# Optimization experiments

Hardware: AMD Instinct MI355X
Metric: run time of the kernel (lower is better)

Reference implementation:

```python
"""Hybrid bidirectional encoder trunk: DEPTH pre-norm residual layers, each with one
parallel-head-group token mixer (differential attention | LongNet-style dilated
sliding-window attention | multi-head latent attention) followed by a gated MLP with
a centred depthwise convolution, then a final RMSNorm.

Inputs : x (BATCH, SEQ, D_MODEL) float32 plus per-layer parameters stacked on a
         leading DEPTH axis.
Output : (BATCH, SEQ, D_MODEL).
"""
import math
import jax, jax.numpy as jnp
from jax import lax
import numpy as np

D_MODEL = 1024
BATCH = 16
SEQ = 2048
DEPTH = 4

D_MIX = D_MODEL
A_HEADS = 4
A_QK_DIM = 32
A_V_DIM = 64
B_HEADS = 4
B_DIM = 64
B_CONFIGS = ((128, 1), (512, 4), (2048, 16))
B_BLOCK = 64
C_HEADS = 8
C_NOPE = 64
C_ROPE = 32
C_V = 64
C_Q_RANK = 256
C_KV_RANK = 128
ROPE_BASE = 10000.0
D_FF = 2816
CONV_W = 3
Q_BLOCK = 128
EPS = 1e-6
NEG = -1e30

A_Q_COLS = A_HEADS * 2 * A_QK_DIM
A_K_COLS = A_HEADS * 2 * A_QK_DIM
A_V_COLS = A_HEADS * A_V_DIM
B_COLS = B_HEADS * B_DIM
IN_SPLITS = (A_Q_COLS, A_K_COLS, A_V_COLS, B_COLS, B_COLS, B_COLS,
             C_Q_RANK, C_KV_RANK, C_ROPE)
N_IN = sum(IN_SPLITS)


def _alibi_slopes():
    n = A_HEADS + B_HEADS
    s = (2.0 ** (-8.0 * np.arange(1, n + 1) / n)).astype(np.float32)
    return jnp.asarray(s[0::2]), jnp.asarray(s[1::2])


def _rmsnorm(x, g):
    xf = x.astype(jnp.float32)
    y = xf * lax.rsqrt(jnp.mean(xf * xf, axis=-1, keepdims=True) + EPS)
    return (y * g.astype(jnp.float32)).astype(x.dtype)


def _heads(t, n_heads):
    b, s, _ = t.shape
    return t.reshape(b, s, n_heads, -1).transpose(0, 2, 1, 3)


def _merge_heads(t):
    b, h, s, d = t.shape
    return t.transpose(0, 2, 1, 3).reshape(b, s, h * d)


def _rope(t, cos, sin):
    half = t.shape[-1] // 2
    t1 = t[..., :half].astype(jnp.float32)
    t2 = t[..., half:].astype(jnp.float32)
    return jnp.concatenate([t1 * cos - t2 * sin, t2 * cos + t1 * sin], axis=-1).astype(t.dtype)


def _sweep_queries(block_fn, qs):
    b, h, s, _ = qs[0].shape
    nq = s // Q_BLOCK
    blocks = tuple(q.reshape(b, h, nq, Q_BLOCK, q.shape[-1]).transpose(2, 0, 1, 3, 4) for q in qs)
    out = lax.map(lambda a: block_fn(a[0], *a[1]), (jnp.arange(nq), blocks))
    return out.transpose(1, 2, 0, 3, 4).reshape(b, h, s, -1)


def _diff_attention(q1, q2, k1, k2, v, lam, slopes):
    s_len = k1.shape[2]
    scale = A_QK_DIM ** -0.5
    kpos = jnp.arange(s_len)

    def block(i, qb1, qb2):
        qpos = i * Q_BLOCK + jnp.arange(Q_BLOCK)
        dist = jnp.abs(qpos[:, None] - kpos[None, :]).astype(jnp.float32)
        bias = -slopes[:, None, None] * dist
        s1 = jnp.einsum('bhqd,bhkd->bhqk', qb1, k1).astype(jnp.float32) * scale + bias
        s2 = jnp.einsum('bhqd,bhkd->bhqk', qb2, k2).astype(jnp.float32) * scale + bias
        p = jax.nn.softmax(s1, axis=-1) - lam * jax.nn.softmax(s2, axis=-1)
        return jnp.einsum('bhqk,bhkd->bhqd', p.astype(v.dtype), v)

    return _sweep_queries(block, (q1, q2))


def _dilated_branch(q, k, v, window, dil, slopes):
    """Each query t attends to t + dil*j, |j| <= window/(2*dil), keys gathered by stride.
    Returns the branch output (B,H,S,D) and its log softmax denominator (B,H,S)."""
    b, h, s_len, d = q.shape
    half = window // (2 * dil)
    L = s_len // dil
    nb = -(-L // B_BLOCK)
    lp = nb * B_BLOCK
    scale = d ** -0.5

    def to_sub(t):
        t = t.reshape(b, h, L, dil, d).transpose(0, 1, 3, 2, 4)
        return jnp.pad(t, ((0, 0), (0, 0), (0, 0), (0, lp - L), (0, 0)))

    def band(t):
        tb = t.reshape(b, h, dil, nb, B_BLOCK, d)
        tb = jnp.pad(tb, ((0, 0), (0, 0), (0, 0), (1, 1), (0, 0), (0, 0)))
        return jnp.concatenate([tb[:, :, :, :-2], tb[:, :, :, 1:-1], tb[:, :, :, 2:]], axis=4)

    qb = to_sub(q).reshape(b, h, dil, nb, B_BLOCK, d)
    kb = band(to_sub(k))
    vb = band(to_sub(v))
    sc = jnp.einsum('bhrnqd,bhrnkd->bhrnqk', qb, kb).astype(jnp.float32) * scale
    a_idx = jnp.arange(B_BLOCK)
    c_idx = jnp.arange(3 * B_BLOCK)
    rel = c_idx[None, :] - B_BLOCK - a_idx[:, None]
    kidx = (jnp.arange(nb)[:, None, None] - 1) * B_BLOCK + c_idx[None, None, :]
    valid = (jnp.abs(rel) <= half)[None] & (kidx >= 0) & (kidx < L)
    dist = (dil * jnp.abs(rel)).astype(jnp.float32)
    bias = -slopes[:, None, None, None, None] * dist
    sc = jnp.where(valid, sc + bias, NEG)
    m = jnp.max(sc, axis=-1, keepdims=True)
    p = jnp.exp(sc - m)
    den = jnp.sum(p, axis=-1, keepdims=True)
    o = jnp.einsum('bhrnqk,bhrnkd->bhrnqd', (p / den).astype(v.dtype), vb)
    lse = (m + jnp.log(den))[..., 0]
    o = o.reshape(b, h, dil, lp, d)[:, :, :, :L].transpose(0, 1, 3, 2, 4).reshape(b, h, s_len, d)
    lse = lse.reshape(b, h, dil, lp)[:, :, :, :L].transpose(0, 1, 3, 2).reshape(b, h, s_len)
    return o, lse


def _dilated_attention(q, k, v, slopes):
    outs, lses = [], []
    for window, dil in B_CONFIGS:
        o, lse = _dilated_branch(q, k, v, window, dil, slopes)
        outs.append(o)
        lses.append(lse)
    w = jax.nn.softmax(jnp.stack(lses, axis=0), axis=0)
    o = jnp.sum(w[..., None] * jnp.stack(outs, axis=0).astype(jnp.float32), axis=0)
    return o.astype(q.dtype)


def _mla_attention(q_nope, q_rope, k_nope, k_rope, v):
    scale = (C_NOPE + C_ROPE) ** -0.5

    def block(i, qn, qr):
        s = (jnp.einsum('bhqd,bhkd->bhqk', qn, k_nope)
             + jnp.einsum('bhqr,bkr->bhqk', qr, k_rope)).astype(jnp.float32) * scale
        p = jax.nn.softmax(s, axis=-1)
        return jnp.einsum('bhqk,bhkd->bhqd', p.astype(v.dtype), v)

    return _sweep_queries(block, (q_nope, q_rope))


def setup_inputs(seed: int = 0) -> dict:
    key = jax.random.key(seed)
    ks = jax.random.split(key, 20)
    f32 = jnp.float32

    def nrm(k, shape, scale):
        return jax.random.normal(k, shape, f32) * scale

    def gain(k, shape):
        return 1.0 + 0.01 * jax.random.normal(k, shape, f32)

    return {
        "x": jax.random.normal(ks[0], (BATCH, SEQ, D_MODEL), f32),
        "w_in": nrm(ks[1], (DEPTH, D_MODEL, N_IN), D_MODEL ** -0.5),
        "g_attn": gain(ks[2], (DEPTH, D_MODEL)),
        "a_lq1": nrm(ks[3], (DEPTH, A_QK_DIM), 0.1),
        "a_lk1": nrm(ks[4], (DEPTH, A_QK_DIM), 0.1),
        "a_lq2": nrm(ks[5], (DEPTH, A_QK_DIM), 0.1),
        "a_lk2": nrm(ks[6], (DEPTH, A_QK_DIM), 0.1),
        "a_subln": gain(ks[7], (DEPTH, A_V_DIM)),
        "c_g_q": gain(ks[8], (DEPTH, C_Q_RANK)),
        "c_w_uq": nrm(ks[9], (DEPTH, C_Q_RANK, C_HEADS * (C_NOPE + C_ROPE)), C_Q_RANK ** -0.5),
        "c_g_kv": gain(ks[10], (DEPTH, C_KV_RANK)),
        "c_w_ukv": nrm(ks[11], (DEPTH, C_KV_RANK, C_HEADS * (C_NOPE + C_V)), C_KV_RANK ** -0.5),
        "w_out": nrm(ks[12], (DEPTH, D_MIX, D_MODEL), D_MIX ** -0.5),
        "g_ffn": gain(ks[13], (DEPTH, D_MODEL)),
        "w_up": nrm(ks[14], (DEPTH, D_MODEL, 2 * D_FF), D_MODEL ** -0.5),
        "conv_w": nrm(ks[15], (DEPTH, CONV_W, 2 * D_FF), CONV_W ** -0.5),
        "conv_b": nrm(ks[16], (DEPTH, 2 * D_FF), 0.01),
        "w_down": nrm(ks[17], (DEPTH, D_FF, D_MODEL), D_FF ** -0.5),
        "g_final": gain(ks[18], (D_MODEL,)),
    }


def reference(x, w_in, g_attn, a_lq1, a_lk1, a_lq2, a_lk2, a_subln, c_g_q, c_w_uq,
              c_g_kv, c_w_ukv, w_out, g_ffn, w_up, conv_w, conv_b, w_down, g_final):
    b, s_len, _ = x.shape
    slopes_a, slopes_b = _alibi_slopes()
    pos = jnp.arange(s_len, dtype=jnp.float32)
    inv_freq = ROPE_BASE ** (-jnp.arange(0, C_ROPE, 2, dtype=jnp.float32) / C_ROPE)
    ang = pos[:, None] * inv_freq[None, :]
    cos, sin = jnp.cos(ang), jnp.sin(ang)
    split_idx = [int(i) for i in np.cumsum(IN_SPLITS)[:-1]]

    for l in range(DEPTH):
        h = _rmsnorm(x, g_attn[l])
        proj = h @ w_in[l]
        a_q, a_k, a_v, b_q, b_k, b_v, c_q, c_kv, c_kr = jnp.split(proj, split_idx, axis=-1)

        a_q = a_q.reshape(b, s_len, A_HEADS, 2, A_QK_DIM).transpose(0, 2, 3, 1, 4)
        a_k = a_k.reshape(b, s_len, A_HEADS, 2, A_QK_DIM).transpose(0, 2, 3, 1, 4)
        lam_init = 0.8 - 0.6 * math.exp(-0.3 * l)
        lam = (jnp.exp(jnp.sum(a_lq1[l].astype(jnp.float32) * a_lk1[l].astype(jnp.float32)))
               - jnp.exp(jnp.sum(a_lq2[l].astype(jnp.float32) * a_lk2[l].astype(jnp.float32)))
               + lam_init)
        a_o = _diff_attention(a_q[:, :, 0], a_q[:, :, 1], a_k[:, :, 0], a_k[:, :, 1],
                              _heads(a_v, A_HEADS), lam, slopes_a)
        a_o = _rmsnorm(a_o, a_subln[l]) * (1.0 - lam_init)
        a_out = _merge_heads(a_o)

        b_o = _dilated_attention(_heads(b_q, B_HEADS), _heads(b_k, B_HEADS),
                                 _heads(b_v, B_HEADS), slopes_b)
        b_out = _merge_heads(b_o)

        cq = _rmsnorm(c_q, c_g_q[l]) @ c_w_uq[l]
        cq = cq.reshape(b, s_len, C_HEADS, C_NOPE + C_ROPE)
        q_nope = cq[..., :C_NOPE].transpose(0, 2, 1, 3)
        q_rope = _rope(cq[..., C_NOPE:], cos[:, None, :], sin[:, None, :]).transpose(0, 2, 1, 3)
        ckv = (_rmsnorm(c_kv, c_g_kv[l]) @ c_w_ukv[l]).reshape(b, s_len, C_HEADS, C_NOPE + C_V)
        k_nope = ckv[..., :C_NOPE].transpose(0, 2, 1, 3)
        c_v = ckv[..., C_NOPE:].transpose(0, 2, 1, 3)
        k_rope = _rope(c_kr, cos, sin)
        c_out = _merge_heads(_mla_attention(q_nope, q_rope, k_nope, k_rope, c_v))

        mix = jnp.concatenate([a_out, b_out, c_out], axis=-1)
        x = x + mix @ w_out[l]

        h = _rmsnorm(x, g_ffn[l])
        u = h @ w_up[l]
        up = jnp.pad(u, ((0, 0), (1, 1), (0, 0)))
        cw = conv_w[l]
        u = up[:, :-2] * cw[0] + up[:, 1:-1] * cw[1] + up[:, 2:] * cw[2] + conv_b[l]
        gate, val = u[..., :D_FF], u[..., D_FF:]
        x = x + (jax.nn.silu(gate) * val) @ w_down[l]

    return _rmsnorm(x, g_final)
```

## Files before the change

kernel.hip:

```cpp
#include <hip/hip_runtime.h>
#include <hip/hip_cooperative_groups.h>
#include <cstdint>
#include <cstdio>
namespace cg = cooperative_groups;

#define LAS __attribute__((address_space(3)))
typedef unsigned short bf16_t;
typedef short bf16x8 __attribute__((ext_vector_type(8)));
typedef short s16x4 __attribute__((ext_vector_type(4)));
typedef float f32x4 __attribute__((ext_vector_type(4)));
typedef float f32x2 __attribute__((ext_vector_type(2)));
typedef float f32x16 __attribute__((ext_vector_type(16)));
typedef unsigned u32x4 __attribute__((ext_vector_type(4)));
typedef unsigned u32x2 __attribute__((ext_vector_type(2)));
typedef __bf16 bf16x2_t __attribute__((ext_vector_type(2)));

constexpr int T_TOK = 32768, SEQ = 2048, DM = 1024, DEPTH = 4;
constexpr int NPROJ = 2048, NIN = 1952, DFF = 2816, NUP = 5632;
constexpr int NCQ = 768, NCKV = 1024;
constexpr float EPS = 1e-6f;
constexpr float LOG2E = 1.4426950408889634f;

constexpr size_t MiB = 1u << 20;
constexpr size_t WS_BAR = 0, WS_BAR_BYTES = 16384;
constexpr size_t WS_LAM = 512 * 1024;
constexpr size_t WS_COS = 576 * 1024, WS_SIN = 704 * 1024;
constexpr size_t WS_W = 1 * MiB;
constexpr size_t W_IN = 0, W_OUT = W_IN + (size_t)NPROJ * DM * 2, W_UP = W_OUT + (size_t)DM * DM * 2, W_DOWN = W_UP + (size_t)NUP * DM * 2,
                 W_UQ = W_DOWN + (size_t)DM * DFF * 2, W_UKV = W_UQ + (size_t)NCQ * 256 * 2, W_LAYER = W_UKV + (size_t)NCKV * 128 * 2;
static_assert(W_LAYER * DEPTH <= 93 * MiB, "weights");
constexpr size_t WS_XB = 94 * MiB, WS_PROJ = 158 * MiB, WS_CQ = 286 * MiB, WS_CKV = 334 * MiB, WS_MIX = 398 * MiB;
constexpr size_t WS_SSQA = 462 * MiB, WS_SSQB = 464 * MiB, WS_SSQQ = 466 * MiB, WS_SSQKV = 467 * MiB, WS_END = 468 * MiB;
constexpr size_t WS_ACT = 158 * MiB, WS_UBND = 334 * MiB;
static_assert(WS_ACT + (size_t)T_TOK * DFF * 2 <= WS_UBND && WS_UBND + (size_t)512 * 4 * NUP * 2 <= WS_MIX, "overlay");

constexpr int LDS_BYTES = 147456;
#ifndef MK_SKIP
#define MK_SKIP 0
#endif
#ifndef MK_DUP_PRO
#define MK_DUP_PRO 1
#endif
#ifndef MK_DUP_SYNC
#define MK_DUP_SYNC 1
#endif
#ifndef MK_DUP_MLA
#define MK_DUP_MLA 1
#endif
#ifndef MK_DUP_BAR
#define MK_DUP_BAR 1
#endif
#ifndef MK_DUP_UP
#define MK_DUP_UP 1
#endif
#ifndef MK_DUP_IN
#define MK_DUP_IN 1
#endif
#ifndef MK_DUP_AB
#define MK_DUP_AB 1
#endif
#ifndef MK_DUP_C
#define MK_DUP_C 1
#endif

struct Params {
    const float* x; const float* w_in; const float* g_attn; const float* a_lq1; const float* a_lk1; const float* a_lq2; const float* a_lk2;
    const float* a_subln; const float* c_g_q; const float* c_w_uq; const float* c_g_kv; const float* c_w_ukv; const float* w_out; const float* g_ffn;
    const float* w_up; const float* conv_w; const float* conv_b; const float* w_down; const float* g_final;
    float* out; unsigned char* ws;
};

__device__ __forceinline__ unsigned cvtpk(float lo, float hi) { f32x2 v = {lo, hi}; bf16x2_t b = __builtin_convertvector(v, bf16x2_t); return __builtin_bit_cast(unsigned, b); }
__device__ __forceinline__ void st16_wt(void* p, u32x4 v) { *(u32x4*)p = v; }
__device__ __forceinline__ void st8_wt(void* p, u32x2 v) { *(u32x2*)p = v; }
__device__ __forceinline__ float bf2f(unsigned short b) { return __uint_as_float((unsigned)b << 16); }
__device__ __forceinline__ float wave_sum(float v) {
#pragma unroll
    for (int o = 1; o < 64; o <<= 1) v += __shfl_xor(v, o);
    return v;
}
__device__ __forceinline__ float ld_agent(const float* p) { return __hip_atomic_load(p, __ATOMIC_RELAXED, __HIP_MEMORY_SCOPE_AGENT); }
template <int NS> __device__ __forceinline__ float ssq_sum(const float* p) {
    float t = 0.f;
#pragma unroll
    for (int i = 0; i < NS / 4; ++i) { const f32x4 v = *(const f32x4*)(p + 4 * i); t += (v[0] + v[1]) + (v[2] + v[3]); }
    return t;
}
__device__ __forceinline__ float fast_exp2(float x) { return __builtin_amdgcn_exp2f(x); }
__device__ __forceinline__ float fast_rcp(float x) { return __builtin_amdgcn_rcpf(x); }

namespace pg8 {
constexpr int BM = 256, BK = 64, HALF = 128, HTB = HALF * BK * 2, STAGE_BYTES = 8 * HTB, NXCD = 8, WGM = 8;
__host__ __device__ __forceinline__ int lds_byte(int r, int c) { const int st = (r >> 4) * 2 + (c >> 5), rr = r & 15, cc = c & 31, ob = rr * 64 + cc * 2; return st * 1024 + (ob ^ (((ob >> 9) & 1) << 5)); }
__host__ __device__ __forceinline__ void stage_rc(int b, int& R, int& C) { const int st = b / 1024, sb = b % 1024, swz = sb ^ (((sb >> 9) & 1) << 5); R = (st >> 1) * 16 + swz / 64; C = (st & 1) * 32 + (swz % 64) / 2; }
__host__ __device__ __forceinline__ int perm32(int rho) { const int n = rho >> 4, i = rho & 15; return 8 * (i >> 2) + 4 * n + (i & 3); }
struct Unit { int pm, pn; };
struct Gemm { const bf16_t* A; const bf16_t* Bt; int M, N, K, lda; };
struct StaticOrder {
    int nM, nN, nwg, G, c;
    __device__ void init(int M, int N, int G_, int c_) { nM = M / BM; nN = N / BM; nwg = nM * nN; G = G_; c = c_; }
    __device__ bool next(int i, Unit& u) const {
        const long L = (long)i * G + c; if (L >= nwg) return false;
        int wgid = (int)L; { const int q = nwg / NXCD, r = nwg % NXCD, xcd = wgid % NXCD, off = wgid / NXCD; wgid = (xcd < r ? xcd * (q + 1) : r * (q + 1) + (xcd - r) * q) + off; }
        const int nig = WGM * nN, gid = wgid / nig, fm = gid * WGM, gsz = (nM - fm) < WGM ? (nM - fm) : WGM;
        u.pm = fm + ((wgid % nig) % gsz); u.pn = (wgid % nig) / gsz; return true;
    }
};

template <class Epi>
__device__ __forceinline__ void gemm_phase(LAS unsigned char* lds, const Gemm g, const Epi& E) {
    int tid = threadIdx.x; asm volatile("" : "+v"(tid));
    const int wid = __builtin_amdgcn_readfirstlane(tid >> 6), lane = tid & 63, wr = wid >> 2, wc = wid & 3, fr = lane & 15, fq = lane >> 4;
    int K = g.K, lda = g.lda; asm volatile("" : "+s"(K), "+s"(lda));
    const int nt = K / BK;
    StaticOrder S; S.init(g.M, g.N, (int)gridDim.x, (int)blockIdx.x);
    unsigned voffA[2], voffB[2];
// ... 182 lines not shown
        for (int ai = 0; ai < 2; ++ai) {
#pragma unroll
            for (int m = 0; m < 4; ++m) {
                const float rs = rsqrtf(ssq_sum<16>(ssqx + (size_t)(row0 + ai * 128 + m * 16) * 16) * (1.0f / DM) + EPS);
#pragma unroll
                for (int bj = 0; bj < 2; ++bj) { acc[ai][bj][m][0] = acc[ai][bj][m][0] * rs; acc[ai][bj][m][1] = acc[ai][bj][m][1] * rs; }
            }
            asm volatile("" ::: "memory");
            const int chunk = u.pm * 4 + ai * 2 + wr;
#pragma unroll
            for (int e = 0; e < 2; ++e) {
                const int m = e ? 3 : 0;
                const bool mine = e ? (fr >= 14) : (fr <= 1);
                const int slot = e ? (fr - 12) : fr;
                if (mine) {
#pragma unroll
                    for (int bj = 0; bj < 2; ++bj) {
                        const f32x4 v0 = acc[ai][bj][m][0], v1 = acc[ai][bj][m][1];
                        u32x4 w; w.x = cvtpk(v0[0], v0[1]); w.y = cvtpk(v0[2], v0[3]); w.z = cvtpk(v1[0], v1[1]); w.w = cvtpk(v1[2], v1[3]);
                        *(u32x4*)(UB + ((size_t)chunk * 4 + slot) * NUP + bj * DFF + gcol) = w;
                    }
                }
            }
            asm volatile("" ::: "memory");
#pragma unroll
            for (int n = 0; n < 2; ++n) {
                unsigned wpk[4][2]; float rlo[4];
#pragma unroll
                for (int i = 0; i < 4; ++i) {
                    const int cg_ = gcol + 4 * n + i, cv_ = cg_ + DFF;
                    const float g0 = cw[cg_], g1 = cw[NUP + cg_], g2 = cw[2 * NUP + cg_], gb = cb[cg_];
                    const float h0 = cw[cv_], h1 = cw[NUP + cv_], h2 = cw[2 * NUP + cv_], hb = cb[cv_];
                    float gt[4];
                    {
                        float pg[4], ng[4];
#pragma unroll
                        for (int m = 0; m < 4; ++m) { pg[m] = dpp_rot<0x121>(acc[ai][0][m][n][i]); ng[m] = dpp_rot<0x12F>(acc[ai][0][m][n][i]); }
#pragma unroll
                        for (int m = 0; m < 4; ++m) {
                            const float gp = (fr == 0) ? (m ? pg[m - 1] : 0.f) : pg[m], gn = (fr == 15) ? (m < 3 ? ng[m + 1] : 0.f) : ng[m];
                            const float t = g0 * gp + g1 * acc[ai][0][m][n][i] + g2 * gn + gb;
                            gt[m] = t * fast_rcp(1.f + fast_exp2(-LOG2E * t));
                        }
                    }
                    asm volatile("" : "+v"(gt[0]), "+v"(gt[1]), "+v"(gt[2]), "+v"(gt[3]));
                    {
                        float pv[4], nv[4];
#pragma unroll
                        for (int m = 0; m < 4; ++m) { pv[m] = dpp_rot<0x121>(acc[ai][1][m][n][i]); nv[m] = dpp_rot<0x12F>(acc[ai][1][m][n][i]); }
#pragma unroll
                        for (int m = 0; m < 4; ++m) {
                            const float vp = (fr == 0) ? (m ? pv[m - 1] : 0.f) : pv[m], vn = (fr == 15) ? (m < 3 ? nv[m + 1] : 0.f) : nv[m];
                            const float vl = h0 * vp + h1 * acc[ai][1][m][n][i] + h2 * vn + hb;
                            const float rv = gt[m] * vl;
                            if (i & 1) wpk[m][i >> 1] = cvtpk(rlo[m], rv); else rlo[m] = rv;
                        }
                    }
                    asm volatile("" ::: "memory");
                }
#pragma unroll
                for (int m = 0; m < 4; ++m) { u32x2 w; w.x = wpk[m][0]; w.y = wpk[m][1];
                    st8_wt(ACT + (size_t)(row0 + ai * 128 + m * 16) * DFF + gcol + 4 * n, w); }
                asm volatile("" ::: "memory");
            }
        }
    }
};

constexpr int AT_BUF = 20480, AT_V = 12288, AT_TAB = 3 * AT_BUF;
__device__ __forceinline__ float xmax(float a) { auto rr = __builtin_amdgcn_permlane32_swap(__float_as_uint(a), __float_as_uint(a), false, false); return fmaxf(__uint_as_float(rr[0]), __uint_as_float(rr[1])); }
__device__ __forceinline__ float xsum(float a) { auto rr = __builtin_amdgcn_permlane32_swap(__float_as_uint(a), __float_as_uint(a), false, false); return __uint_as_float(rr[0]) + __uint_as_float(rr[1]); }
typedef short v4i16_t __attribute__((ext_vector_type(4)));
__device__ __forceinline__ s16x4 vtr(const LAS unsigned char* p) { return __builtin_bit_cast(s16x4, __builtin_amdgcn_ds_read_tr16_b64_v4i16((LAS v4i16_t*)p)); }

template <int MODE, int NQ>
__device__ __forceinline__ void attn_unit(LAS unsigned char* lds, const Params& P, int layer, int b, int h, int qb) {
    constexpr int NMAP = (MODE == 1) ? 2 : 1, ND0 = (MODE == 0) ? 6 : (MODE == 1 ? 2 : 4), NC = NQ * NMAP, QROWS = 256 * NQ;
    int tid = threadIdx.x; asm volatile("" : "+v"(tid));
    const int lane = tid & 63, r32 = lane & 31, hi = lane >> 5, wave = __builtin_amdgcn_readfirstlane(tid >> 6);
    const bf16_t* proj = (const bf16_t*)(P.ws + WS_PROJ); const bf16_t* cq = (const bf16_t*)(P.ws + WS_CQ); const bf16_t* ckv = (const bf16_t*)(P.ws + WS_CKV);
    bf16_t* mix = (bf16_t*)(P.ws + WS_MIX);
    const size_t rowbase = (size_t)b * SEQ; const int q0 = qb * QROWS;
    const bf16_t *Qp, *Kp, *Vp; int qpitch, kpitch, vpitch, ocol; float c;
    if (MODE == 0) { Qp = cq + h * 96; qpitch = NCQ; Kp = ckv + h * 128; kpitch = NCKV; Vp = ckv + h * 128 + 64; vpitch = NCKV; ocol = 512 + h * 64; c = 0.10206207261596577f * LOG2E; }
    else if (MODE == 1) { Qp = proj + h * 64; qpitch = NPROJ; Kp = proj + 256 + h * 64; kpitch = NPROJ; Vp = proj + 512 + h * 64; vpitch = NPROJ; ocol = h * 64; c = 0.17677669529663687f * LOG2E; }
    else { Qp = proj + 768 + h * 64; qpitch = NPROJ; Kp = proj + 1024 + h * 64; kpitch = NPROJ; Vp = proj + 1280 + h * 64; vpitch = NPROJ; ocol = 256 + h * 64; c = 0.125f * LOG2E; }
    int kt0 = 0, kt1 = SEQ / 64;
    if (MODE == 2) { kt0 = (q0 - 1024) / 64; if (kt0 < 0) kt0 = 0; kt1 = (q0 + QROWS + 1024) / 64; if (kt1 > SEQ / 64) kt1 = SEQ / 64; }
    LAS float* tab = (LAS float*)(lds + AT_TAB);
    if (MODE != 0) {
        const float slope = (MODE == 1) ? exp2f(-(float)(2 * h + 1)) : exp2f(-(float)(2 * h + 2));
        for (int j = tid; j < 4096; j += 512) {
            const int d = (j > 2047) ? (j - 2047) : (2047 - j);
            float v = -slope * LOG2E * (float)d;
            if (MODE == 2) {
                const int mult = (d <= 64 ? 1 : 0) + (((d & 3) == 0 && d <= 256) ? 1 : 0) + (((d & 15) == 0 && d <= 1024) ? 1 : 0);
                v = (mult == 0) ? -1e30f : (mult == 1 ? v : (mult == 2 ? v + 1.0f : v + 1.5849625007211562f));
            }
            tab[j] = v;
        }
    }
    const int qpos0 = q0 + wave * (32 * NQ) + r32;
    bf16x8 qf[NC][ND0];
#pragma unroll
    for (int jq = 0; jq < NQ; ++jq) {
        const bf16_t* qrow = Qp + (rowbase + qpos0 + 32 * jq) * qpitch + hi * 8;
#pragma unroll
        for (int mp = 0; mp < NMAP; ++mp)
#pragma unroll
            for (int d0 = 0; d0 < ND0; ++d0) qf[jq * NMAP + mp][d0] = *(const bf16x8*)(qrow + mp * 32 + d0 * 16);
    }
    u32x4 kreg, kreg2 = (u32x4){0u, 0u, 0u, 0u}, vreg;
#define AT_GLOADK(kt) do { const size_t r_ = rowbase + (size_t)(kt) * 64; \
        kreg = *(const u32x4*)(Kp + (r_ + lane) * kpitch + wave * 8); \
        if (MODE == 0 && wave < 4) kreg2 = *(const u32x4*)(proj + (r_ + lane) * NPROJ + 1920 + wave * 8); } while (0)
#define AT_GLOADV(kt) do { const size_t r_ = rowbase + (size_t)(kt) * 64; \
        vreg = *(const u32x4*)(Vp + (r_ + 16 * (wave & 3) + (lane >> 2)) * vpitch + (wave >> 2) * 32 + (lane & 3) * 8); } while (0)
#define AT_LSTOREK(buf) do { LAS unsigned char* d_ = lds + (buf) * AT_BUF; \
        *(LAS u32x4*)(d_ + wave * 1024 + lane * 16) = kreg; \
        if (MODE == 0 && wave < 4) *(LAS u32x4*)(d_ + (8 + wave) * 1024 + lane * 16) = kreg2; } while (0)
#define AT_LSTOREV(buf) do { LAS unsigned char* d_ = lds + (buf) * AT_BUF; \
        *(LAS u32x4*)(d_ + AT_V + wave * 1024 + lane * 16) = vreg; } while (0)
    float mrun[NC], lrun[NC]; f32x16 o[NC][2];
#pragma unroll
    for (int cc = 0; cc < NC; ++cc) { mrun[cc] = -1e20f; lrun[cc] = 0.f; o[cc][0] = f32x16{}; o[cc][1] = f32x16{}; }
    constexpr int NK = NMAP * ND0;
    const bf16x8 ones8 = (bf16x8){0x3F80, 0x3F80, 0x3F80, 0x3F80, 0x3F80, 0x3F80, 0x3F80, 0x3F80};
    bf16x8 kf[NK]; s16x4 vlo[4], vhi[4];
#define AT_KLOAD(bufbase, hf) do { _Pragma("unroll") for (int j_ = 0; j_ < NK; ++j_) kf[j_] = *(const LAS bf16x8*)((bufbase) + (2 * j_ + hi) * 1024 + (hf) * 512 + r32 * 16); } while (0)
#define AT_VLOAD(bufbase, hf) do { _Pragma("unroll") for (int dv_ = 0; dv_ < 2; ++dv_) _Pragma("unroll") for (int k2_ = 0; k2_ < 2; ++k2_) { \
        vlo[dv_ * 2 + k2_] = vtr((bufbase) + AT_V + vlane + dv_ * 4096 + (2 * (hf) + k2_) * 1024); vhi[dv_ * 2 + k2_] = vtr((bufbase) + AT_V + vlane + dv_ * 4096 + (2 * (hf) + k2_) * 1024 + 512); } } while (0)
    const int vlane = ((lane >> 4) & 1) * 32 + (lane & 3) * 8 + (4 * hi + ((lane & 15) >> 2)) * 64;
    AT_GLOADK(kt0); AT_GLOADV(kt0); AT_LSTOREK(0); AT_LSTOREV(0);
    if (kt0 + 1 < kt1) { AT_GLOADK(kt0 + 1); AT_GLOADV(kt0 + 1); AT_LSTOREK(1); AT_LSTOREV(1); }
    __syncthreads();
    AT_KLOAD(lds, 0);
    int bcur = 0;
    for (int kt = kt0; kt < kt1; ++kt) {
        const int bnx = (bcur == 2) ? 0 : bcur + 1, bn2 = (bnx == 2) ? 0 : bnx + 1;
        const LAS unsigned char* cur = lds + bcur * AT_BUF;
        const LAS unsigned char* nxt = lds + bnx * AT_BUF;
#pragma unroll
        for (int hf = 0; hf < 2; ++hf) {
            if (kt + 2 < kt1) { if (hf == 0) AT_GLOADK(kt + 2); else AT_GLOADV(kt + 2); }
            f32x16 sc[NC];
#pragma unroll
            for (int cc = 0; cc < NC; ++cc) {
                sc[cc] = f32x16{};
#pragma unroll
                for (int d0 = 0; d0 < ND0; ++d0) sc[cc] = __builtin_amdgcn_mfma_f32_32x32x16_bf16(kf[(cc % NMAP) * ND0 + d0], qf[cc][d0], sc[cc], 0, 0, 0);
            }
            __builtin_amdgcn_sched_barrier(0);
            AT_VLOAD(cur, hf);
            if (hf == 0) AT_KLOAD(cur, 1); else if (kt + 1 < kt1) AT_KLOAD(nxt, 0);
            __builtin_amdgcn_sched_barrier(0);
            bf16x8 pw[NC][2];
#pragma unroll
            for (int cc = 0; cc < NC; ++cc) {
                f32x16& s0 = sc[cc];
                float mn;
                if (MODE != 0) {
                    const LAS float* tp = tab + (kt * 64 + hf * 32 + 4 * hi - (qpos0 + 32 * (cc / NMAP)) + 2047);
                    float rm = -3e38f;
#pragma unroll
                    for (int r = 0; r < 16; ++r) { s0[r] = s0[r] * c + tp[(r & 3) + 8 * (r >> 2)]; rm = fmaxf(rm, s0[r]); }
                    rm = xmax(rm);
                    mn = fmaxf(mrun[cc], rm);
// ... 186 lines not shown
    if (threadIdx.x == 0) (void)xb_add(&bar[XB_XCNT(b.x)], 1u);
    return b;
}
__device__ __forceinline__ void xcd_barrier_complete(unsigned* bar, unsigned x, unsigned& nloc, unsigned& nx) {
    const unsigned G = gridDim.x * gridDim.y * gridDim.z;
    unsigned sum, cnt, mine, sp = 0u;
    for (;;) {
        sum = 0u; cnt = 0u; mine = 0u;
#pragma unroll
        for (unsigned j = 0; j < 16; ++j) { const unsigned c = xb_ld(&bar[XB_XCNT(j)]); sum += c; cnt += (c > 0u) ? 1u : 0u; mine = (j == x) ? c : mine; }
        if (sum == G) break;
        __builtin_amdgcn_s_sleep(1);
        if ((++sp & 255u) == 0u) { if (xb_ld(&bar[XB_TMO])) break; if (sp > XB_SPIN_CAP) { atomicAdd(&bar[XB_TMO], 1u); break; } }
    }
    nloc = mine > 0u ? mine : 1u; nx = cnt > 0u ? cnt : 1u;
}
__device__ __forceinline__ void xcd_barrier(const XcdBarrier& b) {
    asm volatile("s_waitcnt vmcnt(0)" ::: "memory");
    __syncthreads();
    if (threadIdx.x == 0) {
        unsigned* bar = b.bar;
        __builtin_amdgcn_s_waitcnt(0);
        unsigned nloc = b.st[0], nx = b.st[1];
        if (nloc == 0u) { xcd_barrier_complete(bar, b.x, nloc, nx); b.st[0] = nloc; b.st[1] = nx; }
        const unsigned old = xb_add(&bar[XB_XSUB(b.x)], 1u);
        const unsigned gen = old / nloc;
        if (old + 1u == (gen + 1u) * nloc) {
            __builtin_amdgcn_fence(__ATOMIC_RELEASE, "agent");
            asm volatile("s_waitcnt vmcnt(0)" ::: "memory");
            const unsigned og = xb_add(&bar[XB_TOP], 1u);
            const unsigned tg = og / nx;
            if (og + 1u == (tg + 1u) * nx) xb_add(&bar[XB_TOPGEN], 1u);
            else XB_SPIN(xb_ld(&bar[XB_TOPGEN]) == tg, bar);
            __builtin_amdgcn_fence(__ATOMIC_ACQUIRE, "agent");
            xb_add(&bar[XB_XGEN(b.x)], 1u);
            asm volatile("s_waitcnt vmcnt(0)" ::: "memory");
        } else {
            XB_SPIN(xb_ld(&bar[XB_XGEN(b.x)]) == gen, bar);
            __builtin_amdgcn_fence(__ATOMIC_ACQUIRE, "agent");
            asm volatile("s_waitcnt vmcnt(0)" ::: "memory");
        }
    }
    __syncthreads();
}

__global__ void __launch_bounds__(512, 2) fwd_megakernel(Params P) {
    extern __shared__ __attribute__((aligned(16))) unsigned char lds_raw[];
    LAS unsigned char* lds = (LAS unsigned char*)lds_raw;
    cg::grid_group grid = cg::this_grid();
#define GRID_SYNC() do { asm volatile("s_waitcnt vmcnt(0) lgkmcnt(0)" ::: "memory"); __syncthreads(); grid.sync(); \
        __builtin_amdgcn_fence(__ATOMIC_ACQUIRE, "agent"); asm volatile("s_waitcnt vmcnt(0)" ::: "memory"); GRID_SYNC2(); } while (0)
#if MK_DUP_SYNC > 1
#define GRID_SYNC2() do { grid.sync(); __builtin_amdgcn_fence(__ATOMIC_ACQUIRE, "agent"); asm volatile("s_waitcnt vmcnt(0)" ::: "memory"); } while (0)
#else
#define GRID_SYNC2() do {} while (0)
#endif
    unsigned char* ws = P.ws;
    float* ssqA = (float*)(ws + WS_SSQA); float* ssqB = (float*)(ws + WS_SSQB); float* ssqQ = (float*)(ws + WS_SSQQ); float* ssqKV = (float*)(ws + WS_SSQKV);
    const float* cost = (const float*)(ws + WS_COS); const float* sint = (const float*)(ws + WS_SIN);
    bf16_t* xb = (bf16_t*)(ws + WS_XB); bf16_t* proj = (bf16_t*)(ws + WS_PROJ); bf16_t* cq = (bf16_t*)(ws + WS_CQ); bf16_t* ckv = (bf16_t*)(ws + WS_CKV);
    bf16_t* mix = (bf16_t*)(ws + WS_MIX); bf16_t* act = (bf16_t*)(ws + WS_ACT); bf16_t* ubnd = (bf16_t*)(ws + WS_UBND);

    volatile LAS unsigned* bst = (volatile LAS unsigned*)(lds + 131072 + 64);
    if (threadIdx.x < 2) bst[threadIdx.x] = 0u;
    __syncthreads();
    const XcdBarrier xbar = xcd_barrier_post((unsigned*)(ws + WS_BAR), bst);
    prologue(P, lds);
#if MK_DUP_PRO > 1
    volatile LAS unsigned* bst = (volatile LAS unsigned*)(lds + 131072 + 64);
    if (threadIdx.x < 2) bst[threadIdx.x] = 0u;
    __syncthreads();
    const XcdBarrier xbar = xcd_barrier_post((unsigned*)(ws + WS_BAR), bst);
    prologue(P, lds);
#endif
    GRID_SYNC();
#if MK_DUP_BAR > 1
#define XBAR() do { xcd_barrier(xbar); xcd_barrier(xbar); } while (0)
#else
#define XBAR() xcd_barrier(xbar)
#endif
    for (int l = 0; l < DEPTH; ++l) {
        const unsigned char* wl = ws + WS_W + (size_t)l * W_LAYER;
#if !(MK_SKIP & 1)
        { pg8::Gemm g{xb, (const bf16_t*)(wl + W_IN), T_TOK, NPROJ, DM, DM}; EpiProj E{proj, ssqA, ssqQ, ssqKV, cost, sint}; pg8::gemm_phase(lds, g, E); }
#if MK_DUP_IN > 1
        { pg8::Gemm g{xb, (const bf16_t*)(wl + W_IN), T_TOK, NPROJ, DM, DM}; EpiProj E{proj, ssqA, ssqQ, ssqKV, cost, sint}; pg8::gemm_phase(lds, g, E); }
#endif
#endif
        XBAR();
#if !(MK_SKIP & 2)
        { pg8::Gemm g{proj + 1536, (const bf16_t*)(wl + W_UQ), T_TOK, NCQ, 256, NPROJ}; EpiMla<true, 8> E{cq, NCQ, ssqQ, 1.0f / 256.0f, cost, sint}; pg8::gemm_phase(lds, g, E); }
        { pg8::Gemm g{proj + 1792, (const bf16_t*)(wl + W_UKV), T_TOK, NCKV, 128, NPROJ}; EpiMla<false, 4> E{ckv, NCKV, ssqKV, 1.0f / 128.0f, cost, sint}; pg8::gemm_phase(lds, g, E); }
#if MK_DUP_MLA > 1
        { pg8::Gemm g{proj + 1536, (const bf16_t*)(wl + W_UQ), T_TOK, NCQ, 256, NPROJ}; EpiMla<true, 8> E{cq, NCQ, ssqQ, 1.0f / 256.0f, cost, sint}; pg8::gemm_phase(lds, g, E); }
        { pg8::Gemm g{proj + 1792, (const bf16_t*)(wl + W_UKV), T_TOK, NCKV, 128, NPROJ}; EpiMla<false, 4> E{ckv, NCKV, ssqKV, 1.0f / 128.0f, cost, sint}; pg8::gemm_phase(lds, g, E); }
#endif
#endif
#if !(MK_SKIP & 4)
        for (int rep_ = 0; rep_ < MK_DUP_AB; ++rep_)
        for (int u = blockIdx.x; u < 1024; u += gridDim.x) {
            if (u < 512) { attn_unit<1, 1>(lds, P, l, u >> 5, (u >> 3) & 3, u & 7); }
            else { const int v = u - 512; int qb = v & 7; if (v >= 256) qb = (qb + 4) & 7; attn_unit<2, 1>(lds, P, l, (v >> 5) & 15, (v >> 3) & 3, qb); }
        }
#endif
        XBAR();
#if !(MK_SKIP & 8)
        for (int rep_ = 0; rep_ < MK_DUP_C; ++rep_)
        for (int u = blockIdx.x; u < 512; u += gridDim.x) attn_unit<0, 2>(lds, P, l, u >> 5, (u >> 2) & 7, u & 3);
#endif
        XBAR();
#if !(MK_SKIP & 16)
        { pg8::Gemm g{mix, (const bf16_t*)(wl + W_OUT), T_TOK, DM, DM, DM}; EpiResid E{xb, ssqB}; pg8::gemm_phase(lds, g, E); }
#endif
        XBAR();
#if !(MK_SKIP & 32)
        { pg8::Gemm g{xb, (const bf16_t*)(wl + W_UP), T_TOK, NUP, DM, DM}; EpiUp E{act, ubnd, ssqB, P.conv_w + (size_t)l * 3 * NUP, P.conv_b + (size_t)l * NUP}; pg8::gemm_phase(lds, g, E); }
#if MK_DUP_UP > 1
        { pg8::Gemm g{xb, (const bf16_t*)(wl + W_UP), T_TOK, NUP, DM, DM}; EpiUp E{act, ubnd, ssqB, P.conv_w + (size_t)l * 3 * NUP, P.conv_b + (size_t)l * NUP}; pg8::gemm_phase(lds, g, E); }
#endif
#endif
        XBAR();
        ffn_fixup(P, l);
        XBAR();
#if !(MK_SKIP & 64)
        { pg8::Gemm g{act, (const bf16_t*)(wl + W_DOWN), T_TOK, DM, DFF, DFF}; EpiResid E{xb, ssqA}; pg8::gemm_phase(lds, g, E); }
#endif
        XBAR();
    }
    for (int i = blockIdx.x * 512 + threadIdx.x; i < T_TOK * (DM / 4); i += gridDim.x * 512) {
        const int row = i >> 8, c4 = i & 255;
        const float rs = rsqrtf(ssq_sum<16>(ssqA + (size_t)row * 16) * (1.0f / DM) + EPS);
        const u32x2 xv = ((const u32x2*)xb)[i]; const f32x4 gv = ((const f32x4*)P.g_final)[c4];
        f32x4 v; v[0] = __uint_as_float(xv.x << 16); v[1] = __uint_as_float(xv.x & 0xffff0000u); v[2] = __uint_as_float(xv.y << 16); v[3] = __uint_as_float(xv.y & 0xffff0000u);
        ((f32x4*)P.out)[i] = v * rs * gv;
    }
}

extern "C" void kernel_launch(void* const* d_in, const int* in_sizes, int n_in, void* d_out, int out_size, void* d_ws, size_t ws_size, hipStream_t stream) {
    static int grid_blocks = 0;
    if (!grid_blocks) {
        if (n_in != 19 || ws_size < WS_END) { fprintf(stderr, "kernel_launch: unexpected n_in %d / ws %zu\n", n_in, ws_size); grid_blocks = -1; return; }
        int dev = 0, cus = 0, per_cu = 0;
        hipGetDevice(&dev);
        hipDeviceGetAttribute(&cus, hipDeviceAttributeMultiprocessorCount, dev);
        hipFuncSetAttribute((const void*)fwd_megakernel, hipFuncAttributeMaxDynamicSharedMemorySize, LDS_BYTES);
        hipOccupancyMaxActiveBlocksPerMultiprocessor(&per_cu, (const void*)fwd_megakernel, 512, LDS_BYTES);
        if (per_cu < 1) { fprintf(stderr, "kernel_launch: occupancy query says %d blocks/CU\n", per_cu); per_cu = 1; }
        grid_blocks = cus * per_cu;
    }
    if (grid_blocks < 0) return;
    Params p{};
    const float** f = (const float**)&p;
    for (int i = 0; i < 19; ++i) f[i] = (const float*)d_in[i];
    p.out = (float*)d_out; p.ws = (unsigned char*)d_ws;
    (void)hipMemsetAsync((char*)d_ws + WS_BAR, 0, WS_BAR_BYTES, stream);
    void* args[] = {&p};
    hipError_t e = hipLaunchCooperativeKernel((const void*)fwd_megakernel, dim3(grid_blocks), dim3(512), args, LDS_BYTES, stream);
    if (e != hipSuccess) fprintf(stderr, "cooperative launch failed: %s (grid %d)\n", hipGetErrorString(e), grid_blocks);
}
```

Baseline: 6.429 ms.

## Pad attention tensor pitches and map attention units to XCDs for L2 locality

Pads the row pitch of the projection, MLA query and MLA key/value buffers by 64 columns so that row strides are no longer powers of two, which is meant to reduce cache set and channel conflicts on strided head loads. With a 256-block grid, it also reassigns attention work units so that all query blocks of a given (batch, head) run on blocks sharing the same XCD (blockIdx & 7). This is intended to keep K/V reuse within one XCD's L2. Both modes' loops are split, and the workspace offsets are moved to fit the larger buffers. The padding costs extra memory, and the new mapping depends on the grid being exactly 256 blocks.

```diff
diff --git a/kernel.hip b/kernel.hip
--- a/kernel.hip
+++ b/kernel.hip
@@ -16,8 +16,8 @@
 typedef __bf16 bf16x2_t __attribute__((ext_vector_type(2)));
 
 constexpr int T_TOK = 32768, SEQ = 2048, DM = 1024, DEPTH = 4;
-constexpr int NPROJ = 2048, NIN = 1952, DFF = 2816, NUP = 5632;
-constexpr int NCQ = 768, NCKV = 1024;
+constexpr int NPROJW = 2048, NPROJ = 2112, NIN = 1952, DFF = 2816, NUP = 5632;
+constexpr int NCQ = 768, NCKV = 1024, PCQ = 832, PCKV = 1088;
 constexpr float EPS = 1e-6f;
 constexpr float LOG2E = 1.4426950408889634f;
 
@@ -26,12 +26,13 @@
 constexpr size_t WS_LAM = 512 * 1024;
 constexpr size_t WS_COS = 576 * 1024, WS_SIN = 704 * 1024;
 constexpr size_t WS_W = 1 * MiB;
-constexpr size_t W_IN = 0, W_OUT = W_IN + (size_t)NPROJ * DM * 2, W_UP = W_OUT + (size_t)DM * DM * 2, W_DOWN = W_UP + (size_t)NUP * DM * 2,
+constexpr size_t W_IN = 0, W_OUT = W_IN + (size_t)NPROJW * DM * 2, W_UP = W_OUT + (size_t)DM * DM * 2, W_DOWN = W_UP + (size_t)NUP * DM * 2,
                  W_UQ = W_DOWN + (size_t)DM * DFF * 2, W_UKV = W_UQ + (size_t)NCQ * 256 * 2, W_LAYER = W_UKV + (size_t)NCKV * 128 * 2;
 static_assert(W_LAYER * DEPTH <= 93 * MiB, "weights");
-constexpr size_t WS_XB = 94 * MiB, WS_PROJ = 158 * MiB, WS_CQ = 286 * MiB, WS_CKV = 334 * MiB, WS_MIX = 398 * MiB;
-constexpr size_t WS_SSQA = 462 * MiB, WS_SSQB = 464 * MiB, WS_SSQQ = 466 * MiB, WS_SSQKV = 467 * MiB, WS_END = 468 * MiB;
-constexpr size_t WS_ACT = 158 * MiB, WS_UBND = 334 * MiB;
+constexpr size_t WS_XB = 94 * MiB, WS_PROJ = 158 * MiB, WS_CQ = 290 * MiB, WS_CKV = 342 * MiB, WS_MIX = 410 * MiB;
+constexpr size_t WS_SSQA = 474 * MiB, WS_SSQB = 476 * MiB, WS_SSQQ = 478 * MiB, WS_SSQKV = 479 * MiB, WS_END = 480 * MiB;
+static_assert(WS_PROJ + (size_t)T_TOK * NPROJ * 2 <= WS_CQ && WS_CQ + (size_t)T_TOK * PCQ * 2 <= WS_CKV && WS_CKV + (size_t)T_TOK * PCKV * 2 <= WS_MIX, "attention tensors");
+constexpr size_t WS_ACT = 158 * MiB, WS_UBND = 342 * MiB;
 static_assert(WS_ACT + (size_t)T_TOK * DFF * 2 <= WS_UBND && WS_UBND + (size_t)512 * 4 * NUP * 2 <= WS_MIX, "overlay");
 
 constexpr int LDS_BYTES = 147456;
@@ -380,7 +381,7 @@
     bf16_t* mix = (bf16_t*)(P.ws + WS_MIX);
     const size_t rowbase = (size_t)b * SEQ; const int q0 = qb * QROWS;
     const bf16_t *Qp, *Kp, *Vp; int qpitch, kpitch, vpitch, ocol; float c;
-    if (MODE == 0) { Qp = cq + h * 96; qpitch = NCQ; Kp = ckv + h * 128; kpitch = NCKV; Vp = ckv + h * 128 + 64; vpitch = NCKV; ocol = 512 + h * 64; c = 0.10206207261596577f * LOG2E; }
+    if (MODE == 0) { Qp = cq + h * 96; qpitch = PCQ; Kp = ckv + h * 128; kpitch = PCKV; Vp = ckv + h * 128 + 64; vpitch = PCKV; ocol = 512 + h * 64; c = 0.10206207261596577f * LOG2E; }
     else if (MODE == 1) { Qp = proj + h * 64; qpitch = NPROJ; Kp = proj + 256 + h * 64; kpitch = NPROJ; Vp = proj + 512 + h * 64; vpitch = NPROJ; ocol = h * 64; c = 0.17677669529663687f * LOG2E; }
     else { Qp = proj + 768 + h * 64; qpitch = NPROJ; Kp = proj + 1024 + h * 64; kpitch = NPROJ; Vp = proj + 1280 + h * 64; vpitch = NPROJ; ocol = 256 + h * 64; c = 0.125f * LOG2E; }
     int kt0 = 0, kt1 = SEQ / 64;
@@ -733,31 +734,44 @@
     for (int l = 0; l < DEPTH; ++l) {
         const unsigned char* wl = ws + WS_W + (size_t)l * W_LAYER;
 #if !(MK_SKIP & 1)
-        { pg8::Gemm g{xb, (const bf16_t*)(wl + W_IN), T_TOK, NPROJ, DM, DM}; EpiProj E{proj, ssqA, ssqQ, ssqKV, cost, sint}; pg8::gemm_phase(lds, g, E); }
+        { pg8::Gemm g{xb, (const bf16_t*)(wl + W_IN), T_TOK, NPROJW, DM, DM}; EpiProj E{proj, ssqA, ssqQ, ssqKV, cost, sint}; pg8::gemm_phase(lds, g, E); }
 #if MK_DUP_IN > 1
-        { pg8::Gemm g{xb, (const bf16_t*)(wl + W_IN), T_TOK, NPROJ, DM, DM}; EpiProj E{proj, ssqA, ssqQ, ssqKV, cost, sint}; pg8::gemm_phase(lds, g, E); }
+        { pg8::Gemm g{xb, (const bf16_t*)(wl + W_IN), T_TOK, NPROJW, DM, DM}; EpiProj E{proj, ssqA, ssqQ, ssqKV, cost, sint}; pg8::gemm_phase(lds, g, E); }
 #endif
 #endif
         XBAR();
 #if !(MK_SKIP & 2)
-        { pg8::Gemm g{proj + 1536, (const bf16_t*)(wl + W_UQ), T_TOK, NCQ, 256, NPROJ}; EpiMla<true, 8> E{cq, NCQ, ssqQ, 1.0f / 256.0f, cost, sint}; pg8::gemm_phase(lds, g, E); }
-        { pg8::Gemm g{proj + 1792, (const bf16_t*)(wl + W_UKV), T_TOK, NCKV, 128, NPROJ}; EpiMla<false, 4> E{ckv, NCKV, ssqKV, 1.0f / 128.0f, cost, sint}; pg8::gemm_phase(lds, g, E); }
+        { pg8::Gemm g{proj + 1536, (const bf16_t*)(wl + W_UQ), T_TOK, NCQ, 256, NPROJ}; EpiMla<true, 8> E{cq, PCQ, ssqQ, 1.0f / 256.0f, cost, sint}; pg8::gemm_phase(lds, g, E); }
+        { pg8::Gemm g{proj + 1792, (const bf16_t*)(wl + W_UKV), T_TOK, NCKV, 128, NPROJ}; EpiMla<false, 4> E{ckv, PCKV, ssqKV, 1.0f / 128.0f, cost, sint}; pg8::gemm_phase(lds, g, E); }
 #if MK_DUP_MLA > 1
-        { pg8::Gemm g{proj + 1536, (const bf16_t*)(wl + W_UQ), T_TOK, NCQ, 256, NPROJ}; EpiMla<true, 8> E{cq, NCQ, ssqQ, 1.0f / 256.0f, cost, sint}; pg8::gemm_phase(lds, g, E); }
-        { pg8::Gemm g{proj + 1792, (const bf16_t*)(wl + W_UKV), T_TOK, NCKV, 128, NPROJ}; EpiMla<false, 4> E{ckv, NCKV, ssqKV, 1.0f / 128.0f, cost, sint}; pg8::gemm_phase(lds, g, E); }
+        { pg8::Gemm g{proj + 1536, (const bf16_t*)(wl + W_UQ), T_TOK, NCQ, 256, NPROJ}; EpiMla<true, 8> E{cq, PCQ, ssqQ, 1.0f / 256.0f, cost, sint}; pg8::gemm_phase(lds, g, E); }
+        { pg8::Gemm g{proj + 1792, (const bf16_t*)(wl + W_UKV), T_TOK, NCKV, 128, NPROJ}; EpiMla<false, 4> E{ckv, PCKV, ssqKV, 1.0f / 128.0f, cost, sint}; pg8::gemm_phase(lds, g, E); }
 #endif
 #endif
 #if !(MK_SKIP & 4)
         for (int rep_ = 0; rep_ < MK_DUP_AB; ++rep_)
-        for (int u = blockIdx.x; u < 1024; u += gridDim.x) {
-            if (u < 512) { attn_unit<1, 1>(lds, P, l, u >> 5, (u >> 3) & 3, u & 7); }
-            else { const int v = u - 512; int qb = v & 7; if (v >= 256) qb = (qb + 4) & 7; attn_unit<2, 1>(lds, P, l, (v >> 5) & 15, (v >> 3) & 3, qb); }
+        {
+            const bool xm = (gridDim.x == 256); const int x_ = blockIdx.x & 7, j_ = blockIdx.x >> 3;
+            for (int u = blockIdx.x, i_ = 0; u < 512; u += gridDim.x, ++i_) {
+                int bh = u >> 3, qb = u & 7; if (xm) { bh = x_ * 8 + i_ * 4 + (j_ >> 3); qb = j_ & 7; }
+                attn_unit<1, 1>(lds, P, l, bh >> 2, bh & 3, qb);
+            }
+            for (int u = blockIdx.x, i_ = 0; u < 512; u += gridDim.x, ++i_) {
+                int bh = (u >> 3) & 63, qb = u & 7; if (u >= 256) qb = (qb + 4) & 7; if (xm) { bh = x_ * 8 + i_ * 4 + (j_ >> 3); qb = ((j_ & 7) + 4 * i_) & 7; }
+                attn_unit<2, 1>(lds, P, l, bh >> 2, bh & 3, qb);
+            }
         }
 #endif
         XBAR();
 #if !(MK_SKIP & 8)
         for (int rep_ = 0; rep_ < MK_DUP_C; ++rep_)
-        for (int u = blockIdx.x; u < 512; u += gridDim.x) attn_unit<0, 2>(lds, P, l, u >> 5, (u >> 2) & 7, u & 3);
+        {
+            const bool xm = (gridDim.x == 256); const int x_ = blockIdx.x & 7, j_ = blockIdx.x >> 3;
+            for (int u = blockIdx.x, i_ = 0; u < 512; u += gridDim.x, ++i_) {
+                int bh = u >> 2, qb = u & 3; if (xm) { bh = x_ * 16 + i_ * 8 + (j_ >> 2); qb = j_ & 3; }
+                attn_unit<0, 2>(lds, P, l, bh >> 3, bh & 7, qb);
+            }
+        }
 #endif
         XBAR();
 #if !(MK_SKIP & 16)
```

After: 6.332 ms. No clear change (-1.5%).
